# Kernel optimization log

Measured on AMD Instinct MI355X. Metric: run time of the kernel, lower is better.

Reference implementation:

```python
"""Hybrid autoregressive decoder trunk of DEPTH layers.

Each layer:
  1) mixing sub-layer: RMSNorm -> adaLN shift/scale from c -> ONE combined input projection whose
     columns are partitioned into three parallel head groups (Hymba-style):
       A: RWKV-7 time mixing (6 heads x 64, data-dependent decay, generalized delta-rule matrix state)
       B: causal Conformer convolution module (256 channels = 4 groups of 64: GLU -> depthwise conv w=31
          -> LayerNorm over channels -> swish)
       C: multi-head latent attention (6 heads, low-rank q / kv compression, decoupled rotary key)
     group outputs are concatenated (384 + 256 + 384 = D_MIX) -> ONE output projection -> RMSNorm
     -> adaLN gate -> residual add.
  2) channel sub-layer: RMSNorm -> adaLN shift/scale -> squared-ReLU MLP (4*D_MODEL) -> RMSNorm
     -> adaLN gate -> residual add.

Inputs:  x (BATCH, SEQ, D_MODEL) f32, c (BATCH, D_MODEL) f32, positions (BATCH, SEQ) int32,
         per-layer weights stacked along a leading DEPTH axis.
Output:  (BATCH, SEQ, D_MODEL)
"""
import jax, jax.numpy as jnp
from jax import lax

D_MODEL = 1024
BATCH = 4
SEQ = 4096
DEPTH = 2

D_MIX = 1024
RWKV_HEAD_DIM = 64
RWKV_HEADS = 6
RWKV_DIM = 384
W_LORA = 32
A_LORA = 32
G_LORA = 64
RWKV_GN_EPS = 64e-5
CONV_DIM = 256
CONV_WIDTH = 31
LN_EPS = 1e-5
MLA_HEADS = 6
QK_NOPE_DIM = 64
QK_ROPE_DIM = 32
V_HEAD_DIM = 64
MLA_DIM = 384
Q_LORA = 256
KV_LORA = 256
ROPE_THETA = 10000.0
Q_BLOCK = 128
D_FF = 4 * D_MODEL
NORM_EPS = 1e-6

P_RWKV = 3 * RWKV_DIM + W_LORA + A_LORA + G_LORA
P_CONV = 2 * CONV_DIM
P_MLA = Q_LORA + KV_LORA + QK_ROPE_DIM
P_IN = P_RWKV + P_CONV + P_MLA


def rms_norm(x, g):
    xf = x.astype(jnp.float32)
    y = xf * lax.rsqrt(jnp.mean(xf * xf, axis=-1, keepdims=True) + NORM_EPS)
    return (y * g.astype(jnp.float32)).astype(x.dtype)


def layer_norm(x, w, b, eps):
    xf = x.astype(jnp.float32)
    mu = jnp.mean(xf, axis=-1, keepdims=True)
    var = jnp.mean(jnp.square(xf - mu), axis=-1, keepdims=True)
    y = (xf - mu) * lax.rsqrt(var + eps)
    return (y * w.astype(jnp.float32) + b.astype(jnp.float32)).astype(x.dtype)


def rwkv7_step(S, inp):
    r_t, w_t, k_t, v_t, a_t, b_t = inp
    Sa = jnp.einsum('bhvk,bhk->bhv', S, a_t)
    S = S * w_t[:, :, None, :] + Sa[..., None] * b_t[:, :, None, :] + v_t[..., None] * k_t[:, :, None, :]
    y = jnp.einsum('bhvk,bhk->bhv', S, r_t)
    return S, y


def rwkv7_time_mix(p, mu, w0, w2, a0, a2, g2, k_k, k_a, r_k, ln_w, ln_b):
    B, T, _ = p.shape
    H, N = RWKV_HEADS, RWKV_HEAD_DIM
    prev = jnp.pad(p, ((0, 0), (1, 0), (0, 0)))[:, :T]
    z = p + (prev - p) * mu
    cuts = [RWKV_DIM, 2 * RWKV_DIM, 3 * RWKV_DIM, 3 * RWKV_DIM + W_LORA, 3 * RWKV_DIM + W_LORA + A_LORA]
    r, k, v, w_lo, a_lo, g_lo = jnp.split(z, cuts, axis=-1)
    w = -jax.nn.softplus(-(w0 + jnp.tanh(w_lo) @ w2)) - 0.5
    a = jax.nn.sigmoid(a0 + a_lo @ a2)
    g = jax.nn.sigmoid(g_lo) @ g2
    kk = (k * k_k).reshape(B, T, H, N).astype(jnp.float32)
    kk = kk * lax.rsqrt(jnp.maximum(jnp.sum(kk * kk, axis=-1, keepdims=True), 1e-24))
    k = k * (1 + (a - 1) * k_a)

    def heads(t):
        return t.reshape(B, T, H, N).astype(jnp.float32)

    r_h, k_h, v_h, a_h = heads(r), heads(k), heads(v), heads(a)
    decay = jnp.exp(-jnp.exp(heads(w)))

    def tmaj(t):
        return jnp.moveaxis(t, 1, 0)

    xs = (tmaj(r_h), tmaj(decay), tmaj(k_h), tmaj(v_h), tmaj(-kk), tmaj(kk * a_h))
    S0 = jnp.zeros((B, H, N, N), jnp.float32)
    _, y = lax.scan(rwkv7_step, S0, xs)
    y = jnp.moveaxis(y, 0, 1)
    m = jnp.mean(y, axis=-1, keepdims=True)
    var = jnp.mean(jnp.square(y - m), axis=-1, keepdims=True)
    y = ((y - m) * lax.rsqrt(var + RWKV_GN_EPS)).reshape(B, T, RWKV_DIM)
    y = y * ln_w.astype(jnp.float32) + ln_b.astype(jnp.float32)
    bonus = jnp.sum(r_h * k_h * r_k.astype(jnp.float32), axis=-1, keepdims=True) * v_h
    y = y + bonus.reshape(B, T, RWKV_DIM)
    return y.astype(p.dtype) * g


def conformer_conv(p, conv_w, conv_b, ln_w, ln_b):
    u, gt = jnp.split(p, 2, axis=-1)
    h = u * jax.nn.sigmoid(gt)
    h = lax.conv_general_dilated(
        h, conv_w[:, None, :], window_strides=(1,), padding=((CONV_WIDTH - 1, 0),),
        dimension_numbers=('NWC', 'WIO', 'NWC'), feature_group_count=CONV_DIM) + conv_b
    h = layer_norm(h, ln_w, ln_b, LN_EPS)
    return jax.nn.silu(h)


def rope_cos_sin(positions):
    inv_freq = 1.0 / (ROPE_THETA ** (jnp.arange(0, QK_ROPE_DIM, 2, dtype=jnp.float32) / QK_ROPE_DIM))
    ang = positions.astype(jnp.float32)[..., None] * inv_freq
    ang = jnp.concatenate([ang, ang], axis=-1)
    return jnp.cos(ang), jnp.sin(ang)


def apply_rope(x, cos, sin):
    xf = x.astype(jnp.float32)
    x1, x2 = jnp.split(xf, 2, axis=-1)
    rot = jnp.concatenate([-x2, x1], axis=-1)
    return (xf * cos + rot * sin).astype(x.dtype)


def mla_attention(p, positions, q_norm, w_uq, kv_norm, w_ukv):
    B, T, _ = p.shape
    H = MLA_HEADS
    q_c, c_kv, k_pe = jnp.split(p, [Q_LORA, Q_LORA + KV_LORA], axis=-1)
    q = (rms_norm(q_c, q_norm) @ w_uq).reshape(B, T, H, QK_NOPE_DIM + QK_ROPE_DIM)
    q_nope, q_pe = q[..., :QK_NOPE_DIM], q[..., QK_NOPE_DIM:]
    kv = (rms_norm(c_kv, kv_norm) @ w_ukv).reshape(B, T, H, QK_NOPE_DIM + V_HEAD_DIM)
    k_nope, v = kv[..., :QK_NOPE_DIM], kv[..., QK_NOPE_DIM:]
    cos, sin = rope_cos_sin(positions)
    q_pe = apply_rope(q_pe, cos[:, :, None, :], sin[:, :, None, :])
    k_pe = apply_rope(k_pe, cos, sin)
    q = jnp.concatenate([q_nope, q_pe], axis=-1).transpose(0, 2, 1, 3)
    k = jnp.concatenate([k_nope, jnp.broadcast_to(k_pe[:, :, None, :], (B, T, H, QK_ROPE_DIM))],
                        axis=-1).transpose(0, 2, 1, 3)
    v = v.transpose(0, 2, 1, 3)
    scale = (QK_NOPE_DIM + QK_ROPE_DIM) ** -0.5
    outs = []
    for i in range(T // Q_BLOCK):
        qs, ke = i * Q_BLOCK, (i + 1) * Q_BLOCK
        s = jnp.einsum('bhqd,bhkd->bhqk', q[:, :, qs:ke], k[:, :, :ke]).astype(jnp.float32) * scale
        mask = (qs + jnp.arange(Q_BLOCK))[:, None] >= jnp.arange(ke)[None, :]
        s = jnp.where(mask, s, -jnp.inf)
        pr = jax.nn.softmax(s, axis=-1).astype(v.dtype)
        outs.append(jnp.einsum('bhqk,bhkd->bhqd', pr, v[:, :, :ke]))
    o = jnp.concatenate(outs, axis=2)
    return o.transpose(0, 2, 1, 3).reshape(B, T, MLA_DIM)


def setup_inputs(seed: int = 0) -> dict:
    key = jax.random.key(seed)
    keys = iter(jax.random.split(key, 40))
    L, D = DEPTH, D_MODEL
    f32 = jnp.float32

    def normal(shape, scale):
        return scale * jax.random.normal(next(keys), shape, f32)

    def gain(shape):
        return 1.0 + normal(shape, 0.05)

    def uniform(shape, lo, hi):
        return jax.random.uniform(next(keys), shape, f32, lo, hi)

    x = normal((BATCH, SEQ, D), 1.0)
    c = normal((BATCH, D), 1.0)
    offset = jax.random.randint(next(keys), (BATCH, 1), 0, 1024, dtype=jnp.int32)
    positions = offset + jnp.arange(SEQ, dtype=jnp.int32)[None, :]
    return {
        "x": x,
        "c": c,
        "positions": positions,
        "g_pre_mix": gain((L, D)),
        "g_post_mix": gain((L, D)),
        "g_pre_ffn": gain((L, D)),
        "g_post_ffn": gain((L, D)),
        "w_ada": normal((L, D, 6 * D), 0.5 * D ** -0.5),
        "b_ada": normal((L, 6 * D), 0.02),
        "w_in": normal((L, D, P_IN), D ** -0.5),
        "w_out": normal((L, D_MIX, D), D_MIX ** -0.5),
        "rwkv_mu": uniform((L, P_RWKV), 0.0, 1.0),
        "rwkv_w0": uniform((L, RWKV_DIM), -6.0, -1.0),
        "rwkv_w2": normal((L, W_LORA, RWKV_DIM), W_LORA ** -0.5),
        "rwkv_a0": normal((L, RWKV_DIM), 0.5),
        "rwkv_a2": normal((L, A_LORA, RWKV_DIM), A_LORA ** -0.5),
        "rwkv_g2": normal((L, G_LORA, RWKV_DIM), G_LORA ** -0.5),
        "rwkv_k_k": 0.85 + normal((L, RWKV_DIM), 0.05),
        "rwkv_k_a": gain((L, RWKV_DIM)),
        "rwkv_r_k": normal((L, RWKV_HEADS, RWKV_HEAD_DIM), 0.1),
        "rwkv_ln_w": gain((L, RWKV_DIM)),
        "rwkv_ln_b": normal((L, RWKV_DIM), 0.02),
        "conv_w": normal((L, CONV_WIDTH, CONV_DIM), CONV_WIDTH ** -0.5),
        "conv_b": normal((L, CONV_DIM), 0.02),
        "conv_ln_w": gain((L, CONV_DIM)),
        "conv_ln_b": normal((L, CONV_DIM), 0.02),
        "mla_q_norm": gain((L, Q_LORA)),
        "mla_w_uq": normal((L, Q_LORA, MLA_HEADS * (QK_NOPE_DIM + QK_ROPE_DIM)), Q_LORA ** -0.5),
        "mla_kv_norm": gain((L, KV_LORA)),
        "mla_w_ukv": normal((L, KV_LORA, MLA_HEADS * (QK_NOPE_DIM + V_HEAD_DIM)), KV_LORA ** -0.5),
        "w_ff1": normal((L, D, D_FF), D ** -0.5),
        "w_ff2": normal((L, D_FF, D), D_FF ** -0.5),
    }


def reference(x, c, positions, g_pre_mix, g_post_mix, g_pre_ffn, g_post_ffn, w_ada, b_ada,
              w_in, w_out, rwkv_mu, rwkv_w0, rwkv_w2, rwkv_a0, rwkv_a2, rwkv_g2, rwkv_k_k,
              rwkv_k_a, rwkv_r_k, rwkv_ln_w, rwkv_ln_b, conv_w, conv_b, conv_ln_w, conv_ln_b,
              mla_q_norm, mla_w_uq, mla_kv_norm, mla_w_ukv, w_ff1, w_ff2):
    cs = jax.nn.silu(c)
    for l in range(DEPTH):
        mod = (cs @ w_ada[l] + b_ada[l])[:, None, :]
        sh1, sc1, gt1, sh2, sc2, gt2 = jnp.split(mod, 6, axis=-1)

        h = rms_norm(x, g_pre_mix[l]) * (1 + sc1) + sh1
        p = h @ w_in[l]
        p_rwkv, p_conv, p_mla = jnp.split(p, [P_RWKV, P_RWKV + P_CONV], axis=-1)
        y_a = rwkv7_time_mix(p_rwkv, rwkv_mu[l], rwkv_w0[l], rwkv_w2[l], rwkv_a0[l], rwkv_a2[l],
                             rwkv_g2[l], rwkv_k_k[l], rwkv_k_a[l], rwkv_r_k[l], rwkv_ln_w[l], rwkv_ln_b[l])
        y_b = conformer_conv(p_conv, conv_w[l], conv_b[l], conv_ln_w[l], conv_ln_b[l])
        y_c = mla_attention(p_mla, positions, mla_q_norm[l], mla_w_uq[l], mla_kv_norm[l], mla_w_ukv[l])
        y = jnp.concatenate([y_a, y_b, y_c], axis=-1) @ w_out[l]
        x = x + gt1 * rms_norm(y, g_post_mix[l])

        h = rms_norm(x, g_pre_ffn[l]) * (1 + sc2) + sh2
        y = jnp.square(jax.nn.relu(h @ w_ff1[l])) @ w_ff2[l]
        x = x + gt2 * rms_norm(y, g_post_ffn[l])
    return x
```

## Files before the change

kernel.hip:

```cpp
#include <hip/hip_runtime.h>
#include <hip/hip_cooperative_groups.h>
#include <cstdio>
namespace cg = cooperative_groups;

#ifndef SINGLE_LAUNCH
#define SINGLE_LAUNCH 1
#endif

#ifndef PROBE_SPLIT
#define PROBE_SPLIT 0
#endif
#ifndef PROBE_PREP
#define PROBE_PREP 0
#endif
#ifndef PROBE_REP
#define PROBE_REP 0
#endif
#define DI __device__ __forceinline__
typedef unsigned short bf16_t;
using bf16x8 = __attribute__((ext_vector_type(8))) short;
using f32x4 = __attribute__((ext_vector_type(4))) float;
using f32x2 = __attribute__((ext_vector_type(2))) float;

constexpr int T_SEQ = 4096;
// ... 449 lines not shown
    }
    asm volatile("s_waitcnt lgkmcnt(0)" ::: "memory");
    __builtin_amdgcn_s_barrier();
    const int ldo = (EPI == EPI_P) ? 2336 : (EPI == EPI_Y) ? 1024 : 4096;
#pragma unroll
    for (int i = 0; i < 8; ++i) {
      const int id = tid + 256 * i, row = id >> 4, cc = (id & 15) * 8;
      uint4 d = *(const uint4*)(Cs + row * 136 + cc);
      if (EPI != EPI_P || n0 + cc < 2336) *(uint4*)((bf16_t*)out0 + (size_t)(m0 + row) * ldo + n0 + cc) = d;
    }
    return;
  }
  if (false) {
    float* Cf = (float*)smem;
#pragma unroll
    for (int mt = 0; mt < 4; ++mt) {
      const int ml = wm * 64 + mt * 16 + qi;
#pragma unroll
      for (int nt = 0; nt < 4; ++nt) {
        const int nl = wn * 64 + nt * 16 + quad * 4;
        f32x4 v = acc[mt][nt];
        *(float4*)(Cf + ml * 132 + nl) = float4{v[0], v[1], v[2], v[3]};
      }
    }
    asm volatile("s_waitcnt lgkmcnt(0)" ::: "memory");
    __builtin_amdgcn_s_barrier();
#pragma unroll
    for (int i = 0; i < 16; ++i) {
      const int id = tid + 256 * i, row = id >> 5, cc = (id & 31) * 4;
      float4 d = *(const float4*)(Cf + row * 132 + cc);
      *(float4*)((float*)out0 + (size_t)(m0 + row) * 1024 + n0 + cc) = d;
    }
    return;
  }
#pragma unroll
  for (int mt = 0; mt < 4; ++mt) {
    const int ml = wm * 64 + mt * 16 + qi;
    const int m = m0 + ml;
    float r = 1.f;
    if (EPI == EPI_Q || EPI == EPI_KV) r = rs[ml];
#pragma unroll
    for (int nt = 0; nt < 4; ++nt) {
      const int nl = wn * 64 + nt * 16 + quad * 4;
      const int n = n0 + nl;
      f32x4 v = acc[mt][nt];
      if (EPI == EPI_P) {
        if (n < 2336) { uint2 o; o.x = pack2(v[0], v[1]); o.y = pack2(v[2], v[3]); *(uint2*)((bf16_t*)out0 + (size_t)m * 2336 + n) = o; }
      } else if (EPI == EPI_Y) {
        *(float4*)((float*)out0 + (size_t)m * 1024 + n) = float4{v[0], v[1], v[2], v[3]};
      } else if (EPI == EPI_FF1) {
        float a = fmaxf(v[0], 0.f), b = fmaxf(v[1], 0.f), c = fmaxf(v[2], 0.f), d = fmaxf(v[3], 0.f);
        uint2 o; o.x = pack2(a * a, b * b); o.y = pack2(c * c, d * d);
        *(uint2*)((bf16_t*)out0 + (size_t)m * 4096 + n) = o;
      } else if (EPI == EPI_Q) {
        if (n < 576) { uint2 o; o.x = pack2(v[0] * r, v[1] * r); o.y = pack2(v[2] * r, v[3] * r); *(uint2*)((bf16_t*)out0 + (size_t)m * 576 + n) = o; }
      } else if (EPI == EPI_KV) {
        const int h = n0 >> 7, b = m >> 12, t = m & 4095;
        if (nl < 64) {
          uint2 o; o.x = pack2(v[0] * r, v[1] * r); o.y = pack2(v[2] * r, v[3] * r);
          *(uint2*)((bf16_t*)out0 + ((size_t)(b * 6 + h) * 4096 + t) * 64 + nl) = o;
        } else {
          bf16_t* vt = (bf16_t*)out1 + ((size_t)(b * 6 + h) * 64 + (nl - 64)) * 4096 + t;
          vt[0] = f2bf(v[0] * r); vt[4096] = f2bf(v[1] * r); vt[8192] = f2bf(v[2] * r); vt[12288] = f2bf(v[3] * r);
        }
      }
    }
  }
}

template <int EPI>
DI void gemm_phase(const bf16_t* A, int lda, const bf16_t* Bt, int K, int NT, char* smem, void* out0, void* out1) {
  if ((NT & 7) == 0 && gridDim.x == 512) {
    const int xcd = blockIdx.x & 7, j = blockIdx.x >> 3;
    const int nsc = NT >> 3, nsuper = 16 * nsc;
    for (int s = xcd; s < nsuper; s += 8) {
      int sm = s / nsc, sn = s - sm * nsc;
      gemm_tile<EPI>(A, lda, Bt, K, (sm * 8 + (j >> 3)) * 128, (sn * 8 + (j & 7)) * 128, smem, out0, out1);
    }
    return;
  }
  if (gridDim.x == 512) {
    const int xcd = blockIdx.x & 7, j = blockIdx.x >> 3;
    for (int idx = j; idx < 16 * NT; idx += 64) {
      int ml = idx / NT, nt = idx - ml * NT;
      gemm_tile<EPI>(A, lda, Bt, K, (xcd * 16 + ml) * 128, nt * 128, smem, out0, out1);
    }
    return;
  }
  const int total = 128 * NT;
  for (int it = blockIdx.x; it < total; it += gridDim.x) {
    int mt = it / NT, nt = it % NT;
    gemm_tile<EPI>(A, lda, Bt, K, mt * 128, nt * 128, smem, out0, out1);
  }
}

DI float ld_shift(const bf16_t* p, size_t m, int t, int col, float mu) {
  const size_t mp = m - (size_t)(t > 0 ? 1 : 0);
  const bf16_t c16 = p[m * 2336 + col], p16 = p[mp * 2336 + col];
  float cur = bf2f(c16);
  float prev = bf2f(p16);
  prev = (t > 0) ? prev : 0.f;
  return cur + (prev - cur) * mu;
}

DI void prep_rwkv_item(const Params& P, int l, int item, char* smem) {
  bf16_t* ZA = (bf16_t*)smem;
  bf16_t* WB = (bf16_t*)(smem + 17408);
  float* ACC = (float*)smem;
  const bf16_t* p = (const bf16_t*)(P.ws + OFF_P);
  bf16_t* SI = (bf16_t*)(P.ws + OFF_SI);
  bf16_t* ycat = (bf16_t*)(P.ws + OFF_H);
  float* bonus = (float*)(P.ws + OFF_BONUS);
  const int tid = threadIdx.x;
  const int h = item % 6, tt = (item / 6) & 63, b = item / 384;
  const int t0 = tt * 64;
  const float* mu = P.mu + l * 1280;
  __syncthreads();
  {
    const bf16_t* lo = (const bf16_t*)(P.ws + OFF_LORA) + h * 8192;
#pragma unroll
    for (int i = 0; i < 4; ++i) {
      int id = tid + 256 * i; int n = id >> 4, kc = (id & 15) * 8;
      *(uint4*)(WB + n * 136 + kc) = *(const uint4*)(lo + n * 128 + kc);
    }
  }
  const float mu_lo = mu[1152 + (tid & 127)];
#pragma unroll 16
  for (int i = 0; i < 32; ++i) {
    int idx = tid + 256 * i; int tok = idx >> 7, j = idx & 127;
    int t = t0 + tok; size_t m = (size_t)b * 4096 + t;
    float z = ld_shift(p, m, t, 1152 + j, mu_lo);
    const float sg_ = sigmoidf_((j < 32) ? 2.f * z : z);
    z = (j < 32) ? (2.f * sg_ - 1.f) : ((j >= 64) ? sg_ : z);
    ZA[tok * 136 + j] = f2bfh(z);
  }
  __syncthreads();
  const int g = tid >> 6, c = tid & 63, col = h * 64 + c;
  {
    const int qi = c & 15, quad = c >> 4;
    bf16x8 af[4];
#pragma unroll
    for (int ks = 0; ks < 4; ++ks) af[ks] = *(const bf16x8*)(ZA + (g * 16 + qi) * 136 + ks * 32 + quad * 8);
    f32x4 cw[4], ca[4], cg2[4];
#pragma unroll
    for (int nt = 0; nt < 4; ++nt) {
      const bf16_t* wb = WB + (nt * 16 + qi) * 136 + quad * 8;
      bf16x8 b0 = *(const bf16x8*)(wb), b1 = *(const bf16x8*)(wb + 32), b2 = *(const bf16x8*)(wb + 64), b3 = *(const bf16x8*)(wb + 96);
      const f32x4 z4 = {0.f, 0.f, 0.f, 0.f};
      cw[nt] = __builtin_amdgcn_mfma_f32_16x16x32_bf16(af[0], b0, z4, 0, 0, 0);
      ca[nt] = __builtin_amdgcn_mfma_f32_16x16x32_bf16(af[1], b1, z4, 0, 0, 0);
      cg2[nt] = __builtin_amdgcn_mfma_f32_16x16x32_bf16(af[2], b2, z4, 0, 0, 0);
      cg2[nt] = __builtin_amdgcn_mfma_f32_16x16x32_bf16(af[3], b3, cg2[nt], 0, 0, 0);
    }
    __syncthreads();
#pragma unroll
    for (int nt = 0; nt < 4; ++nt)
#pragma unroll
      for (int j = 0; j < 4; ++j) {
        const int o = (g * 16 + quad * 4 + j) * 68 + nt * 16 + qi;
        ACC[o] = cw[nt][j]; ACC[64 * 68 + o] = ca[nt][j]; ACC[2 * 64 * 68 + o] = cg2[nt][j];
      }
    asm volatile("s_waitcnt lgkmcnt(0)" ::: "memory");
  }
  const float w0 = P.w0[l * 384 + col], a0 = P.a0[l * 384 + col], kkw = P.k_k[l * 384 + col], kaw = P.k_a[l * 384 + col];
  const float rkw = P.r_k[l * 384 + col];
  const float mu_r = mu[col], mu_k = mu[384 + col], mu_v = mu[768 + col];
#pragma unroll 1
  for (int sub = 0; sub < 4; ++sub) {
    float accw[4], acca[4], accg[4];
    float rsh[4], ksh[4], vsh[4];
#pragma unroll
    for (int i = 0; i < 4; ++i) {
      int t = t0 + g * 16 + sub * 4 + i; size_t m = (size_t)b * 4096 + t;
      rsh[i] = ld_shift(p, m, t, col, mu_r);
      ksh[i] = ld_shift(p, m, t, 384 + col, mu_k);
      vsh[i] = ld_shift(p, m, t, 768 + col, mu_v);
      const int o = (g * 16 + sub * 4 + i) * 68 + c;
      accw[i] = ACC[o]; acca[i] = ACC[64 * 68 + o]; accg[i] = ACC[2 * 64 * 68 + o];
    }
    bf16_t* stg = (bf16_t*)(smem + 52224) + g * 896;
#pragma unroll
    for (int pr = 0; pr < 2; ++pr) {
      float bonv[2];
#pragma unroll
      for (int tk = 0; tk < 2; ++tk) {
        const int i = pr * 2 + tk;
        int t = t0 + g * 16 + sub * 4 + i; size_t m = (size_t)b * 4096 + t;
        float r = rsh[i], k = ksh[i], v = vsh[i];
        float xw = -(w0 + accw[i]);
        float sp = fmaxf(xw, 0.f) + __logf(1.f + __expf(-fabsf(xw)));
        float wl_ = -sp - 0.5f;
        float delta = 1.f - __expf(-__expf(wl_));
        float a = sigmoidf_(a0 + acca[i]);
        float kk = k * kkw;
        float ss = wave_sum(kk * kk);
        kk *= rsqrtf(fmaxf(ss, 1e-24f));
        float k2 = k * (1.f + (a - 1.f) * kaw);
        float bon = wave_sum(r * k2 * rkw);
        bf16_t* sg = stg + tk * 448 + c;
        sg[0] = f2bfh(delta); sg[64] = f2bfh(k2); sg[128] = f2bfh(-kk); sg[192] = f2bfh(kk * a); sg[256] = f2bfh(r); sg[320] = f2bfh(v);
        sg[384] = f2bfh(accg[i]);
        bonv[tk] = bon;
      }
      asm volatile("s_waitcnt lgkmcnt(0)" ::: "memory");
#pragma unroll
      for (int tk = 0; tk < 2; ++tk) {
        const int i = pr * 2 + tk;
        int t = t0 + g * 16 + sub * 4 + i; size_t m = (size_t)b * 4096 + t;
        if (c < 56) {
          uint4 d = *(const uint4*)(stg + tk * 448 + c * 8);
          bf16_t* dst = (c < 48) ? (SI + ((size_t)(b * 6 + h) * 4096 + t) * 384 + c * 8) : (ycat + m * 1024 + h * 64 + (c - 48) * 8);
          *(uint4*)dst = d;
        }
        if (c == 56) bonus[m * 6 + h] = bonv[tk];
      }
      asm volatile("s_waitcnt lgkmcnt(0)" ::: "memory");
    }
  }
}

DI void prep_conv_item(const Params& P, int l, int item, char* smem) {
  float* cv = (float*)smem;
  const bf16_t* p = (const bf16_t*)(P.ws + OFF_P);
  bf16_t* ycat = (bf16_t*)(P.ws + OFF_H);
  const int tid = threadIdx.x;
  const int b = item >> 7, t0 = (item & 127) * 32;
  __syncthreads();
  {
    const int c = tid;
    float hw[62];
#pragma unroll
    for (int j = 0; j < 62; ++j) {
      int t = t0 - 30 + j;
      const int tc = t < 0 ? 0 : t;
      size_t m = (size_t)b * 4096 + tc;
      float u = bf2f(p[m * 2336 + 1280 + c]);
      float gt = bf2f(p[m * 2336 + 1536 + c]);
      float hv = u * sigmoidf_(gt);
      hw[j] = (t >= 0) ? hv : 0.f;
    }
    float wj[31];
#pragma unroll
    for (int j = 0; j < 31; ++j) wj[j] = P.conv_w[(size_t)l * 31 * 256 + j * 256 + c];
    const float bias = P.conv_b[l * 256 + c];
#pragma unroll
    for (int i = 0; i < 32; ++i) {
      float o = bias;
#pragma unroll
      for (int j = 0; j < 31; ++j) fmac(o, hw[i + j], wj[j]);
      cv[i * 256 + c] = o;
    }
  }
  __syncthreads();
  const int w = tid >> 6, lane = tid & 63;
  float lnw[4], lnb[4];
#pragma unroll
  for (int q = 0; q < 4; ++q) { lnw[q] = P.cln_w[l * 256 + lane + 64 * q]; lnb[q] = P.cln_b[l * 256 + lane + 64 * q]; }
  for (int i = 0; i < 8; ++i) {
    int tok = w * 8 + i;
    float v[4]; float s = 0;
#pragma unroll
    for (int q = 0; q < 4; ++q) { v[q] = cv[tok * 256 + lane + 64 * q]; s += v[q]; }
    float mean = wave_sum(s) * (1.f / 256.f);
    float s2 = 0;
#pragma unroll
    for (int q = 0; q < 4; ++q) { float d = v[q] - mean; s2 += d * d; }
    float rstd = rsqrtf(wave_sum(s2) * (1.f / 256.f) + 1e-5f);
    size_t m = (size_t)b * 4096 + t0 + tok;
#pragma unroll
    for (int q = 0; q < 4; ++q) {
      int c = lane + 64 * q;
      float yv = (v[q] - mean) * rstd * lnw[q] + lnb[q];
      ycat[m * 1024 + 384 + c] = f2bf(yv * sigmoidf_(yv));
    }
  }
}

DI float rope_inv_freq(int i) { return exp2f(-(float)i * (13.287712379549449f / 16.f)); }
DI void fast_sincos(float ang, float& s, float& c) {
  float n = rintf(ang * 0.15915494309189535f);
  float r = fmaf(-n, 6.2831855f, ang);
  r = fmaf(-n, -1.7484555e-7f, r);
  s = __sinf(r); c = __cosf(r);
}

DI void prep_kpe_item(const Params& P, int item) {
  const bf16_t* p = (const bf16_t*)(P.ws + OFF_P);
  bf16_t* kpe = (bf16_t*)(P.ws + OFF_KPE);
  const int tid = threadIdx.x;
#pragma unroll 8
  for (int i = 0; i < 16; ++i) {
    int idx = tid + 256 * i;
    size_t m = (size_t)item * 256 + (idx >> 4); int fi = idx & 15;
    float x1 = bf2f(p[m * 2336 + 2304 + fi]), x2 = bf2f(p[m * 2336 + 2320 + fi]);
    float ang = (float)P.pos[m] * rope_inv_freq(fi);
    float cs, sn; fast_sincos(ang, sn, cs);
    kpe[m * 32 + fi] = f2bf(x1 * cs - x2 * sn);
    kpe[m * 32 + 16 + fi] = f2bf(x2 * cs + x1 * sn);
  }
}

constexpr int SCAN_BUF = 16 * 5 * 64 + 256;

DI void scan_chunk(const float* bb, const float* vb, int kq, float& S0, float& S1, float& S2, float& S3, float& ykeep) {
  float4 decA, kvA, avA, bvA, rvA, decB, kvB, avB, bvB, rvB, decC, kvC, avC, bvC, rvC;
  float vvA, vvB, vvC;
  float4 rprev = {0.f, 0.f, 0.f, 0.f};
#define LDSTEP(X, s)                                                                                      \
  {                                                                                                       \
    const float* bn = bb + (s) * 320;                                                                     \
    dec##X = *(const float4*)(bn + 0 * 64); kv##X = *(const float4*)(bn + 1 * 64);                        \
    av##X = *(const float4*)(bn + 2 * 64); bv##X = *(const float4*)(bn + 3 * 64);                         \
    rv##X = *(const float4*)(bn + 4 * 64); vv##X = vb[(s) * 16];                                          \
  }
#define STEP(s, X, PF)                                                                                    \
  {                                                                                                       \
    if ((s) + 2 < 16) LDSTEP(PF, (s) + 2)                                                                 \
    float sa, yv, t0, t1, t2, t3;                                                                         \
    asm volatile(                                                                                         \
        "v_mul_f32 %4, %0, %10\n\t"                                                                       \
        "v_mul_f32 %5, %0, %26\n\t"                                                                       \
        "v_fmac_f32 %4, %1, %11\n\t"                                                                      \
        "v_fmac_f32 %5, %1, %27\n\t"                                                                      \
        "v_fmac_f32 %4, %2, %12\n\t"                                                                      \
        "v_fmac_f32 %5, %2, %28\n\t"                                                                      \
        "v_fmac_f32 %4, %3, %13\n\t"                                                                      \
        "v_fmac_f32 %5, %3, %29\n\t"                                                                      \
        "v_mul_f32 %6, %0, %14\n\t"                                                                       \
        "v_mul_f32 %7, %1, %15\n\t"                                                                       \
        "v_add_f32_dpp %4, %4, %4 quad_perm:[1,0,3,2] row_mask:0xf bank_mask:0xf bound_ctrl:1\n\t"        \
        "v_add_f32_dpp %5, %5, %5 quad_perm:[1,0,3,2] row_mask:0xf bank_mask:0xf bound_ctrl:1\n\t"        \
        "v_mul_f32 %8, %2, %16\n\t"                                                                       \
        "v_add_f32_dpp %4, %4, %4 quad_perm:[2,3,0,1] row_mask:0xf bank_mask:0xf bound_ctrl:1\n\t"        \
        "v_add_f32_dpp %5, %5, %5 quad_perm:[2,3,0,1] row_mask:0xf bank_mask:0xf bound_ctrl:1\n\t"        \
        "v_mul_f32 %9, %3, %17\n\t"                                                                       \
        "v_add_f32_dpp %4, %4, %4 row_half_mirror row_mask:0xf bank_mask:0xf bound_ctrl:1\n\t"            \
        "v_add_f32_dpp %5, %5, %5 row_half_mirror row_mask:0xf bank_mask:0xf bound_ctrl:1\n\t"            \
        "v_fmac_f32 %6, %30, %18\n\t"                                                                     \
        "v_add_f32_dpp %4, %4, %4 row_mirror row_mask:0xf bank_mask:0xf bound_ctrl:1\n\t"                 \
        "v_add_f32_dpp %5, %5, %5 row_mirror row_mask:0xf bank_mask:0xf bound_ctrl:1\n\t"                 \
        "v_fmac_f32 %7, %30, %19\n\t"                                                                     \
        "v_fmac_f32 %8, %30, %20\n\t"                                                                     \
        "v_fmac_f32 %9, %30, %21\n\t"                                                                     \
        "v_fma_f32 %0, %4, %22, %6\n\t"                                                                   \
        "v_fma_f32 %1, %4, %23, %7\n\t"                                                                   \
        "v_fma_f32 %2, %4, %24, %8\n\t"                                                                   \
        "v_fma_f32 %3, %4, %25, %9\n\t"                                                                   \
        : "+v"(S0), "+v"(S1), "+v"(S2), "+v"(S3), "=&v"(sa), "=&v"(yv), "=&v"(t0), "=&v"(t1), "=&v"(t2), "=&v"(t3) \
        : "v"(av##X.x), "v"(av##X.y), "v"(av##X.z), "v"(av##X.w),                                         \
          "v"(dec##X.x), "v"(dec##X.y), "v"(dec##X.z), "v"(dec##X.w),                                     \
          "v"(kv##X.x), "v"(kv##X.y), "v"(kv##X.z), "v"(kv##X.w),                                         \
          "v"(bv##X.x), "v"(bv##X.y), "v"(bv##X.z), "v"(bv##X.w),                                         \
          "v"(rprev.x), "v"(rprev.y), "v"(rprev.z), "v"(rprev.w), "v"(vv##X));                            \
    if ((s) > 0) ykeep = (kq == (s) - 1) ? yv : ykeep;                                                    \
    rprev = rv##X;                                                                                        \
  }
  LDSTEP(A, 0) LDSTEP(B, 1)
  STEP(0, A, C) STEP(1, B, A) STEP(2, C, B) STEP(3, A, C) STEP(4, B, A) STEP(5, C, B)
  STEP(6, A, C) STEP(7, B, A) STEP(8, C, B) STEP(9, A, C) STEP(10, B, A) STEP(11, C, B)
  STEP(12, A, C) STEP(13, B, A) STEP(14, C, B) STEP(15, A, C)
#undef STEP
#undef LDSTEP
  {
    float yv = S0 * rprev.x;
    yv = fmaf(S1, rprev.y, yv); yv = fmaf(S2, rprev.z, yv); yv = fmaf(S3, rprev.w, yv);
    yv = allreduce16(yv);
    ykeep = (kq == 15) ? yv : ykeep;
  }
}

DI void scan_store8(float* d, uint4 r, int mode) {
  float f0 = bflo(r.x), f1 = bfhi(r.x), f2 = bflo(r.y), f3 = bfhi(r.y);
  float f4 = bflo(r.z), f5 = bfhi(r.z), f6 = bflo(r.w), f7 = bfhi(r.w);
  if (mode == 2) { f0 = 1.f - f0; f1 = 1.f - f1; f2 = 1.f - f2; f3 = 1.f - f3; f4 = 1.f - f4; f5 = 1.f - f5; f6 = 1.f - f6; f7 = 1.f - f7; }
  if (mode) { *(float4*)d = float4{f0, f1, f2, f3}; *(float4*)(d + 4) = float4{f4, f5, f6, f7}; }
}

DI void scan_item(const Params& P, int item, char* smem) {
  float* buf = (float*)smem;
  const int tid = threadIdx.x;
  const int qr = item & 3, h = (item >> 2) % 6, b = item / 24;
  const bf16_t* SI = (const bf16_t*)(P.ws + OFF_SI) + (size_t)(b * 6 + h) * 4096 * 384;
  float* yraw = (float*)(P.ws + OFF_YRAW) + (size_t)b * 4096 * 1168 + h * 64 + qr * 16;
  const int kq = tid & 15, rowl = tid >> 4;
  int off0, off1, off2, md0, md1, md2;
#define SCAN_CONST(i, OFF, MD)                                                           \
  {                                                                                      \
    int e = (tid + 256 * (i)) * 8; int step = e / 384; int within = e - step * 384;      \
    int vec = within >> 6, c0 = within & 63;                                             \
    if (vec < 5) { OFF = (step * 5 + vec) * 64 + c0; MD = (vec == 0) ? 2 : 1; }          \
    else if ((c0 >> 4) == qr) { OFF = 5120 + step * 16 + (c0 & 15); MD = 1; }            \
    else { OFF = 0; MD = 0; }                                                            \
  }
  SCAN_CONST(0, off0, md0) SCAN_CONST(1, off1, md1) SCAN_CONST(2, off2, md2)
#undef SCAN_CONST
  const bf16_t* sp = SI + tid * 8;
  uint4 a0, a1, a2, b0, b1, b2, c0, c1, c2, d0, d1, d2;
#define SLOAD(ch, R0, R1, R2) { const bf16_t* q_ = sp + (size_t)(ch) * 6144; R0 = *(const uint4*)q_; R1 = *(const uint4*)(q_ + 2048); R2 = *(const uint4*)(q_ + 4096); }
#define SSTORE(bi, R0, R1, R2) { float* d_ = buf + (bi) * SCAN_BUF; scan_store8(d_ + off0, R0, md0); scan_store8(d_ + off1, R1, md1); scan_store8(d_ + off2, R2, md2); }
#define LBAR { asm volatile("s_waitcnt lgkmcnt(0)" ::: "memory"); __builtin_amdgcn_s_barrier(); }
  __syncthreads();
  SLOAD(0, a0, a1, a2) SLOAD(1, b0, b1, b2) SLOAD(2, c0, c1, c2) SLOAD(3, d0, d1, d2)
  SSTORE(0, a0, a1, a2)
  LBAR
  float S0 = 0.f, S1 = 0.f, S2 = 0.f, S3 = 0.f;
  const float* bb0 = buf + kq * 4;
  const float* bb1 = buf + SCAN_BUF + kq * 4;
  const float* vb0 = buf + 5120 + rowl;
  const float* vb1 = buf + SCAN_BUF + 5120 + rowl;
  float* yp = yraw + (size_t)kq * 1168 + rowl;
  for (int ch = 0; ch < 256; ch += 4) {
    float yk;
    const int n4 = (ch + 4 < 256) ? ch + 4 : 255, n5 = (ch + 5 < 256) ? ch + 5 : 255;
    const int n6 = (ch + 6 < 256) ? ch + 6 : 255, n7 = (ch + 7 < 256) ? ch + 7 : 255;
    yk = 0.f; scan_chunk(bb0, vb0, kq, S0, S1, S2, S3, yk);
    yp[(size_t)(ch + 0) * 16 * 1168] = yk;
    SSTORE(1, b0, b1, b2) SLOAD(n4, a0, a1, a2) LBAR
    yk = 0.f; scan_chunk(bb1, vb1, kq, S0, S1, S2, S3, yk);
    yp[(size_t)(ch + 1) * 16 * 1168] = yk;
    SSTORE(0, c0, c1, c2) SLOAD(n5, b0, b1, b2) LBAR
    yk = 0.f; scan_chunk(bb0, vb0, kq, S0, S1, S2, S3, yk);
    yp[(size_t)(ch + 2) * 16 * 1168] = yk;
    SSTORE(1, d0, d1, d2) SLOAD(n6, c0, c1, c2) LBAR
    yk = 0.f; scan_chunk(bb1, vb1, kq, S0, S1, S2, S3, yk);
    yp[(size_t)(ch + 3) * 16 * 1168] = yk;
    SSTORE(0, a0, a1, a2) SLOAD(n7, d0, d1, d2) LBAR
  }
#undef SLOAD
#undef SSTORE
#undef LBAR
}

DI void load_q(const int* __restrict__ pos, const bf16_t* __restrict__ Q, int b, int h, int t, int quad, float qscale,
               bf16x8& f0, bf16x8& f1, bf16x8& f2) {
  const bf16_t* qrow = Q + ((size_t)b * 4096 + t) * 576 + h * 96;
  {
    uint4 v = *(const uint4*)(qrow + quad * 8);
    uint4 o;
    o.x = pack2(bflo(v.x) * qscale, bfhi(v.x) * qscale); o.y = pack2(bflo(v.y) * qscale, bfhi(v.y) * qscale);
    o.z = pack2(bflo(v.z) * qscale, bfhi(v.z) * qscale); o.w = pack2(bflo(v.w) * qscale, bfhi(v.w) * qscale);
    f0 = __builtin_bit_cast(bf16x8, o);
  }
  {
    uint4 v = *(const uint4*)(qrow + 32 + quad * 8);
    uint4 o;
    o.x = pack2(bflo(v.x) * qscale, bfhi(v.x) * qscale); o.y = pack2(bflo(v.y) * qscale, bfhi(v.y) * qscale);
    o.z = pack2(bflo(v.z) * qscale, bfhi(v.z) * qscale); o.w = pack2(bflo(v.w) * qscale, bfhi(v.w) * qscale);
    f1 = __builtin_bit_cast(bf16x8, o);
  }
  {
    uint4 v = *(const uint4*)(qrow + 64 + quad * 8);
    uint4 u = *(const uint4*)(qrow + 64 + (quad ^ 2) * 8);
    const float posf = (float)pos[(size_t)b * 4096 + t];
    const float sgn = (quad < 2) ? -1.f : 1.f;
    const int fb = (quad & 1) * 8;
    uint4 o;
#define ROPE2(dst, vs, us, j0)                                                                 \
    {                                                                                          \
      float c0, s0, c1, s1;                                                                    \
      fast_sincos(posf * rope_inv_freq(fb + (j0)), s0, c0);                                    \
      fast_sincos(posf * rope_inv_freq(fb + (j0) + 1), s1, c1);                                \
      dst = pack2((bflo(vs) * c0 + sgn * bflo(us) * s0) * qscale, (bfhi(vs) * c1 + sgn * bfhi(us) * s1) * qscale); \
    }
    ROPE2(o.x, v.x, u.x, 0) ROPE2(o.y, v.y, u.y, 2) ROPE2(o.z, v.z, u.z, 4) ROPE2(o.w, v.w, u.w, 6)
#undef ROPE2
    f2 = __builtin_bit_cast(bf16x8, o);
  }
}

DI void attn_item(const Params& P, int item, char* smem) {
  bf16_t* Ks = (bf16_t*)smem;
  bf16_t* Vs = Ks + 2 * 64 * 104;
  const int tid = threadIdx.x, lane = tid & 63, w = tid >> 6, qi = lane & 15, quad = lane >> 4;
  const int qb = 31 - item / 24, bh = item % 24, b = bh / 6, h = bh % 6;
  const bf16_t* Q = (const bf16_t*)(P.ws + OFF_Q);
  const bf16_t* Kn = (const bf16_t*)(P.ws + OFF_KN) + (size_t)bh * 4096 * 64;
  const bf16_t* Kpe = (const bf16_t*)(P.ws + OFF_KPE) + (size_t)b * 4096 * 32;
  const bf16_t* Vt = (const bf16_t*)(P.ws + OFF_VT) + (size_t)bh * 64 * 4096;
  bf16_t* ycat = (bf16_t*)(P.ws + OFF_H);
  const int q0 = qb * 128 + w * 32;
  const float qscale = 0.10206207261596575f * 1.4426950408889634f;
  __syncthreads();
  bf16x8 qfA0, qfA1, qfA2, qfB0, qfB1, qfB2;
  load_q(P.pos, Q, b, h, q0 + qi, quad, qscale, qfA0, qfA1, qfA2);
  load_q(P.pos, Q, b, h, q0 + 16 + qi, quad, qscale, qfB0, qfB1, qfB2);
  f32x4 oacc[4][2];
#pragma unroll
  for (int i = 0; i < 4; ++i) { oacc[i][0] = f32x4{0.f, 0.f, 0.f, 0.f}; oacc[i][1] = f32x4{0.f, 0.f, 0.f, 0.f}; }
  float mrun[2] = {-1e30f, -1e30f}, lrun[2] = {0.f, 0.f};
  const int nkt = (qb + 1) * 2;
  uint4 rk0, rk1, rk2, rv0, rv1;
  const int a_r0 = tid >> 3, a_c0 = (tid & 7) * 8;
  const int a_r2 = tid >> 2, a_c2 = (tid & 3) * 8;
#define ALOAD(kt)                                                                         \
  {                                                                                       \
    rk0 = *(const uint4*)(Kn + ((size_t)(kt) * 64 + a_r0) * 64 + a_c0);                   \
    rk1 = *(const uint4*)(Kn + ((size_t)(kt) * 64 + a_r0 + 32) * 64 + a_c0);              \
    rv0 = *(const uint4*)(Vt + (size_t)a_r0 * 4096 + (kt) * 64 + a_c0);                   \
    rv1 = *(const uint4*)(Vt + (size_t)(a_r0 + 32) * 4096 + (kt) * 64 + a_c0);            \
    rk2 = *(const uint4*)(Kpe + ((size_t)(kt) * 64 + a_r2) * 32 + a_c2);                  \
  }
#define ASTORE(bi)                                                                        \
  {                                                                                       \
    *(uint4*)(Ks + ((bi) * 64 + a_r0) * 104 + a_c0) = rk0;                                \
    *(uint4*)(Ks + ((bi) * 64 + a_r0 + 32) * 104 + a_c0) = rk1;                           \
    *(uint4*)(Vs + ((bi) * 64 + a_r0) * 72 + a_c0) = rv0;                                 \
    *(uint4*)(Vs + ((bi) * 64 + a_r0 + 32) * 72 + a_c0) = rv1;                            \
    *(uint4*)(Ks + ((bi) * 64 + a_r2) * 104 + 64 + a_c2) = rk2;                           \
  }
  ALOAD(0);
  ASTORE(0);
  __syncthreads();
  for (int kt = 0; kt < nkt; ++kt) {
    const int cur = kt & 1;
    if (kt + 1 < nkt) ALOAD(kt + 1);
    if (kt * 64 <= q0 + 31) {
      const bf16_t* ks_ = Ks + cur * 64 * 104;
      const bf16_t* vs_ = Vs + cur * 64 * 72;
      f32x4 st[4][2];
#pragma unroll
      for (int i = 0; i < 4; ++i) { st[i][0] = f32x4{0.f, 0.f, 0.f, 0.f}; st[i][1] = f32x4{0.f, 0.f, 0.f, 0.f}; }
#define QK_STEP(ks, QA, QB)                                                                          \
      _Pragma("unroll") for (int kti = 0; kti < 4; ++kti) {                                          \
        bf16x8 kf = *(const bf16x8*)(ks_ + (kti * 16 + qi) * 104 + (ks) * 32 + quad * 8);           \
        st[kti][0] = __builtin_amdgcn_mfma_f32_16x16x32_bf16(kf, QA, st[kti][0], 0, 0, 0);           \
        st[kti][1] = __builtin_amdgcn_mfma_f32_16x16x32_bf16(kf, QB, st[kti][1], 0, 0, 0);           \
      }
      QK_STEP(0, qfA0, qfB0)
      QK_STEP(1, qfA1, qfB1)
      QK_STEP(2, qfA2, qfB2)
#undef QK_STEP
      const bool need_mask = (kt * 64 + 63 > q0);
#pragma unroll
      for (int qt = 0; qt < 2; ++qt) {
        const int qq = q0 + qt * 16 + qi;
        if (need_mask) {
#pragma unroll
          for (int kti = 0; kti < 4; ++kti)
#pragma unroll
            for (int j = 0; j < 4; ++j) {
              int key = kt * 64 + kti * 16 + quad * 4 + j;
              if (key > qq) st[kti][qt][j] = -1e30f;
            }
        }
        float mx = -1e30f;
#pragma unroll
        for (int kti = 0; kti < 4; ++kti)
#pragma unroll
          for (int j = 0; j < 4; ++j) mx = fmaxf(mx, st[kti][qt][j]);
        mx = fmaxf(mx, __shfl_xor(mx, 16));
        mx = fmaxf(mx, __shfl_xor(mx, 32));
        const float mnew = fmaxf(mrun[qt], mx);
        const float alpha = exp2f(mrun[qt] - mnew);
        float ls = 0.f;
#pragma unroll
        for (int kti = 0; kti < 4; ++kti)
#pragma unroll
          for (int j = 0; j < 4; ++j) { float pv = exp2f(st[kti][qt][j] - mnew); st[kti][qt][j] = pv; ls += pv; }
        lrun[qt] = lrun[qt] * alpha + ls;
        mrun[qt] = mnew;
#pragma unroll
        for (int d = 0; d < 4; ++d) { oacc[d][qt][0] *= alpha; oacc[d][qt][1] *= alpha; oacc[d][qt][2] *= alpha; oacc[d][qt][3] *= alpha; }
      }
#pragma unroll
      for (int k2 = 0; k2 < 2; ++k2) {
        bf16x8 pf[2];
#pragma unroll
        for (int qt = 0; qt < 2; ++qt) {
          uint4 o;
          o.x = pack2(st[k2 * 2][qt][0], st[k2 * 2][qt][1]); o.y = pack2(st[k2 * 2][qt][2], st[k2 * 2][qt][3]);
          o.z = pack2(st[k2 * 2 + 1][qt][0], st[k2 * 2 + 1][qt][1]); o.w = pack2(st[k2 * 2 + 1][qt][2], st[k2 * 2 + 1][qt][3]);
          pf[qt] = __builtin_bit_cast(bf16x8, o);
        }
#pragma unroll
        for (int d = 0; d < 4; ++d) {
          const bf16_t* vp = vs_ + (d * 16 + qi) * 72 + k2 * 32 + quad * 4;
          uint2 lo = *(const uint2*)vp, hi = *(const uint2*)(vp + 16);
          uint4 vv; vv.x = lo.x; vv.y = lo.y; vv.z = hi.x; vv.w = hi.y;
          bf16x8 vf = __builtin_bit_cast(bf16x8, vv);
          oacc[d][0] = __builtin_amdgcn_mfma_f32_16x16x32_bf16(vf, pf[0], oacc[d][0], 0, 0, 0);
          oacc[d][1] = __builtin_amdgcn_mfma_f32_16x16x32_bf16(vf, pf[1], oacc[d][1], 0, 0, 0);
        }
      }
    }
    if (kt + 1 < nkt) ASTORE(cur ^ 1);
    __syncthreads();
  }
#undef ALOAD
#undef ASTORE
#pragma unroll
  for (int qt = 0; qt < 2; ++qt) {
    float l = lrun[qt];
    l += __shfl_xor(l, 16);
    l += __shfl_xor(l, 32);
    const float inv = 1.f / l;
    const size_t m = (size_t)b * 4096 + q0 + qt * 16 + qi;
#pragma unroll
    for (int d = 0; d < 4; ++d) {
      uint2 o; o.x = pack2(oacc[d][qt][0] * inv, oacc[d][qt][1] * inv); o.y = pack2(oacc[d][qt][2] * inv, oacc[d][qt][3] * inv);
      *(uint2*)(ycat + m * 1024 + 640 + h * 64 + d * 16 + quad * 4) = o;
    }
  }
}

DI void post_phase(const Params& P, int l) {
  const float* yraw = (const float*)(P.ws + OFF_YRAW);
  const bf16_t* SI = (const bf16_t*)(P.ws + OFF_SI);
  const float* bonus = (const float*)(P.ws + OFF_BONUS);
  bf16_t* ycat = (bf16_t*)(P.ws + OFF_H);
  const int lane = threadIdx.x & 63, w = threadIdx.x >> 6;
  float lnw[6], lnb[6];
#pragma unroll
  for (int h = 0; h < 6; ++h) { lnw[h] = P.rln_w[l * 384 + h * 64 + lane]; lnb[h] = P.rln_b[l * 384 + h * 64 + lane]; }
  for (int m = blockIdx.x * 4 + w; m < 16384; m += gridDim.x * 4) {
    const int b = m >> 12, t = m & 4095;
    float y[6], v[6], g[6], bo[6];
#pragma unroll
    for (int h = 0; h < 6; ++h) {
      y[h] = yraw[(size_t)m * 1168 + h * 64 + lane];
      v[h] = bf2f(SI[((size_t)(b * 6 + h) * 4096 + t) * 384 + 320 + lane]);
      g[h] = bf2f(ycat[(size_t)m * 1024 + h * 64 + lane]);
      bo[h] = bonus[(size_t)m * 6 + h];
    }
#pragma unroll
    for (int h = 0; h < 6; ++h) {
      float mean = wave_sum(y[h]) * (1.f / 64.f);
      float d = y[h] - mean;
      float var = wave_sum(d * d) * (1.f / 64.f);
      float yn = d * rsqrtf(var + 64e-5f) * lnw[h] + lnb[h];
      float o = (yn + bo[h] * v[h]) * g[h];
      ycat[(size_t)m * 1024 + h * 64 + lane] = f2bfh(o);
    }
  }
}

template <int PH>
DI void run_phase(const Params& P, char* smem, int* s_item, const XcdBarrier& xb) {
  char* ws = P.ws;
  float* mod = (float*)(ws + OFF_MOD);
  int* cnt = (int*)(ws + OFF_CNT);
  bf16_t* Hb = (bf16_t*)(ws + OFF_H);
  if (PH == 0) {
    if (blockIdx.x == 0 && threadIdx.x < 64) cnt[threadIdx.x] = 0;
    mod_items(P, smem);
    convert_layer(P, 0, smem);
    return;
  }
  if (PH == NPHASE - 1) {
    const float* m1 = mod + (size_t)(1 * 4) * 6144;
    row_pass(P.out, (const bf16_t*)(ws + OFF_Y), m1 + 5 * 1024, P.g_post_ffn + 1024, P.out, nullptr, nullptr, nullptr, nullptr);
    return;
  }
  constexpr int l = (PH - 1) / 9, sub = (PH - 1) % 9;
  const float* ml = mod + (size_t)(l * 4) * 6144;
  if (sub == 0) {
    if (l == 0) {
      row_pass(P.x, nullptr, nullptr, nullptr, nullptr, P.g_pre_mix, ml + 1024, ml, Hb);
    } else {
      convert_layer(P, l, smem);
      const float* mp = mod + (size_t)((l - 1) * 4) * 6144;
      row_pass(P.out, (const bf16_t*)(ws + OFF_Y), mp + 5 * 1024, P.g_post_ffn + (l - 1) * 1024, P.out,
               P.g_pre_mix + l * 1024, ml + 1024, ml, Hb);
    }
  } else if (sub == 1) {
    for (int rep = 0; rep < 1 + ((PROBE_REP >> 0) & 1); ++rep)
    gemm_phase<EPI_P>(Hb, 1024, (const bf16_t*)(ws + OFF_WIN), 1024, 19, smem, ws + OFF_P, nullptr);
  } else if (sub == 2) {
    for (int i = blockIdx.x; i < 1536; i += gridDim.x) prep_rwkv_item(P, l, i, smem);
  } else if (sub == 3) {
    const int NS = 96, G = gridDim.x;
    unsigned* sub_ctr = (unsigned*)&cnt[8 + l];
    if (G >= 2 * NS) {
      if ((int)blockIdx.x < NS) {
        __builtin_amdgcn_s_setprio(3);
        scan_item(P, blockIdx.x, smem);
        __builtin_amdgcn_s_setprio(0);
        sub_barrier_wait(sub_ctr, (unsigned)(G - NS));
      } else {
        const int G2 = G - NS, b2 = blockIdx.x - NS;
        for (int i = b2; i < 768; i += G2)
          gemm_tile<EPI_KV>((const bf16_t*)(ws + OFF_P) + 2048, 2336, (const bf16_t*)(ws + OFF_WUKV), 256, (i / 6) * 128, (i % 6) * 128, smem, ws + OFF_KN, ws + OFF_VT);
        int bid = (b2 + G2 - (768 % G2)) % G2;
        for (int i = bid; i < 640; i += G2)
          gemm_tile<EPI_Q>((const bf16_t*)(ws + OFF_P) + 1792, 2336, (const bf16_t*)(ws + OFF_WUQ), 256, (i / 5) * 128, (i % 5) * 128, smem, ws + OFF_Q, nullptr);
        bid = (b2 + G2 - ((768 + 640) % G2)) % G2;
        for (int i = bid; i < 512; i += G2) prep_conv_item(P, l, i, smem);
        bid = (b2 + G2 - ((768 + 640 + 512) % G2)) % G2;
        for (int i = bid; i < 64; i += G2) prep_kpe_item(P, i);
        sub_barrier(sub_ctr, (unsigned)G2);
      }
    } else {
      for (int i = blockIdx.x; i < 768; i += G)
        gemm_tile<EPI_KV>((const bf16_t*)(ws + OFF_P) + 2048, 2336, (const bf16_t*)(ws + OFF_WUKV), 256, (i / 6) * 128, (i % 6) * 128, smem, ws + OFF_KN, ws + OFF_VT);
      for (int i = blockIdx.x; i < 640; i += G)
        gemm_tile<EPI_Q>((const bf16_t*)(ws + OFF_P) + 1792, 2336, (const bf16_t*)(ws + OFF_WUQ), 256, (i / 5) * 128, (i % 5) * 128, smem, ws + OFF_Q, nullptr);
      for (int i = blockIdx.x; i < 512; i += G) prep_conv_item(P, l, i, smem);
      for (int i = blockIdx.x; i < 64; i += G) prep_kpe_item(P, i);
      for (int it = blockIdx.x; it < NS; it += G) scan_item(P, it, smem);
      xcd_barrier(xb);
    }
    while (true) {
      __syncthreads();
      if (threadIdx.x == 0) *s_item = atomicAdd(&cnt[l], 1);
      __syncthreads();
      int item = *s_item;
      if (item >= 768) break;
      attn_item(P, item, smem);
    }
  } else if (sub == 4) {
    post_phase(P, l);
  } else if (sub == 5) {
    for (int rep = 0; rep < 1 + ((PROBE_REP >> 3) & 1); ++rep)
    gemm_phase<EPI_Y>(Hb, 1024, (const bf16_t*)(ws + OFF_WOUT), 1024, 8, smem, ws + OFF_Y, nullptr);
  } else if (sub == 6) {
    const float* xs = (l == 0) ? P.x : P.out;
    row_pass(xs, (const bf16_t*)(ws + OFF_Y), ml + 2 * 1024, P.g_post_mix + l * 1024, P.out,
             P.g_pre_ffn + l * 1024, ml + 4 * 1024, ml + 3 * 1024, Hb);
  } else if (sub == 7) {
    for (int rep = 0; rep < 1 + ((PROBE_REP >> 4) & 1); ++rep)
    gemm_phase<EPI_FF1>(Hb, 1024, (const bf16_t*)(ws + OFF_WFF1), 1024, 32, smem, ws + OFF_HID, nullptr);
  } else if (sub == 8) {
    for (int rep = 0; rep < 1 + ((PROBE_REP >> 5) & 1); ++rep)
    gemm_phase<EPI_Y>((const bf16_t*)(ws + OFF_HID), 4096, (const bf16_t*)(ws + OFF_WFF2), 4096, 8, smem, ws + OFF_Y, nullptr);
  }
}

__global__ void __launch_bounds__(256, 2) fwd_kernel(Params P, int ph_begin, int ph_end, int use_cg) {
  __shared__ __attribute__((aligned(16))) char smem[74752];
  __shared__ int s_item;
  __shared__ uint4 xb_words;
// ... 45 lines not shown
```

Baseline: 2.363 ms.

## Triple-buffer RWKV scan LDS chunks and preload next chunk's first steps

The RWKV-7 scan moves from double-buffered to triple-buffered LDS staging. The store of the chunk after next is issued before computing the current chunk, so a single barrier per chunk replaces the store-then-barrier pattern. The first two steps of the next chunk are also read from LDS during the tail of the current chunk, hiding LDS latency at chunk boundaries. This costs more LDS (a third buffer) and extra registers for the preread state, which could lower occupancy or cause spills.

Result: no change. 2.326 ms (-1.5%).

```diff
diff --git a/kernel.hip b/kernel.hip
--- a/kernel.hip
+++ b/kernel.hip
@@ -775,9 +775,19 @@
 
 constexpr int SCAN_BUF = 16 * 5 * 64 + 256;
 
-DI void scan_chunk(const float* bb, const float* vb, int kq, float& S0, float& S1, float& S2, float& S3, float& ykeep) {
-  float4 decA, kvA, avA, bvA, rvA, decB, kvB, avB, bvB, rvB, decC, kvC, avC, bvC, rvC;
-  float vvA, vvB, vvC;
+struct ScanPre { float4 d0, k0, a0, b0, r0, d1, k1, a1, b1, r1; float v0, v1; };
+DI void scan_preread(ScanPre& p, const float* bb, const float* vb) {
+  p.d0 = *(const float4*)(bb + 0 * 64); p.k0 = *(const float4*)(bb + 1 * 64); p.a0 = *(const float4*)(bb + 2 * 64);
+  p.b0 = *(const float4*)(bb + 3 * 64); p.r0 = *(const float4*)(bb + 4 * 64); p.v0 = vb[0];
+  p.d1 = *(const float4*)(bb + 320 + 0 * 64); p.k1 = *(const float4*)(bb + 320 + 1 * 64); p.a1 = *(const float4*)(bb + 320 + 2 * 64);
+  p.b1 = *(const float4*)(bb + 320 + 3 * 64); p.r1 = *(const float4*)(bb + 320 + 4 * 64); p.v1 = vb[16];
+}
+DI void scan_chunk(const float* bb, const float* vb, const float* bbn, const float* vbn, ScanPre& pre, int kq,
+                   float& S0, float& S1, float& S2, float& S3, float& ykeep) {
+  float4 decA = pre.d0, kvA = pre.k0, avA = pre.a0, bvA = pre.b0, rvA = pre.r0;
+  float4 decB = pre.d1, kvB = pre.k1, avB = pre.a1, bvB = pre.b1, rvB = pre.r1;
+  float4 decC, kvC, avC, bvC, rvC;
+  float vvA = pre.v0, vvB = pre.v1, vvC;
   float4 rprev = {0.f, 0.f, 0.f, 0.f};
 #define LDSTEP(X, s)                                                                                      \
   {                                                                                                       \
@@ -828,10 +838,12 @@
     if ((s) > 0) ykeep = (kq == (s) - 1) ? yv : ykeep;                                                    \
     rprev = rv##X;                                                                                        \
   }
-  LDSTEP(A, 0) LDSTEP(B, 1)
   STEP(0, A, C) STEP(1, B, A) STEP(2, C, B) STEP(3, A, C) STEP(4, B, A) STEP(5, C, B)
   STEP(6, A, C) STEP(7, B, A) STEP(8, C, B) STEP(9, A, C) STEP(10, B, A) STEP(11, C, B)
-  STEP(12, A, C) STEP(13, B, A) STEP(14, C, B) STEP(15, A, C)
+  STEP(12, A, C) STEP(13, B, A)
+  scan_preread(pre, bbn, vbn);
+  __builtin_amdgcn_sched_barrier(0);
+  STEP(14, C, B) STEP(15, A, C)
 #undef STEP
 #undef LDSTEP
   {
@@ -868,37 +880,44 @@
   SCAN_CONST(0, off0, md0) SCAN_CONST(1, off1, md1) SCAN_CONST(2, off2, md2)
 #undef SCAN_CONST
   const bf16_t* sp = SI + tid * 8;
-  uint4 a0, a1, a2, b0, b1, b2, c0, c1, c2, d0, d1, d2;
+  uint4 a0, a1, a2, b0, b1, b2, c0, c1, c2;
 #define SLOAD(ch, R0, R1, R2) { const bf16_t* q_ = sp + (size_t)(ch) * 6144; R0 = *(const uint4*)q_; R1 = *(const uint4*)(q_ + 2048); R2 = *(const uint4*)(q_ + 4096); }
 #define SSTORE(bi, R0, R1, R2) { float* d_ = buf + (bi) * SCAN_BUF; scan_store8(d_ + off0, R0, md0); scan_store8(d_ + off1, R1, md1); scan_store8(d_ + off2, R2, md2); }
 #define LBAR { asm volatile("s_waitcnt lgkmcnt(0)" ::: "memory"); __builtin_amdgcn_s_barrier(); }
-  __syncthreads();
-  SLOAD(0, a0, a1, a2) SLOAD(1, b0, b1, b2) SLOAD(2, c0, c1, c2) SLOAD(3, d0, d1, d2)
-  SSTORE(0, a0, a1, a2)
+#define CL(x) (((x) < 256) ? (x) : 255)
+  __syncthreads();
+  SLOAD(0, a0, a1, a2) SLOAD(1, b0, b1, b2) SLOAD(2, c0, c1, c2)
+  SSTORE(0, a0, a1, a2) SSTORE(1, b0, b1, b2)
+  SLOAD(3, a0, a1, a2) SLOAD(4, b0, b1, b2)
   LBAR
   float S0 = 0.f, S1 = 0.f, S2 = 0.f, S3 = 0.f;
   const float* bb0 = buf + kq * 4;
   const float* bb1 = buf + SCAN_BUF + kq * 4;
+  const float* bb2 = buf + 2 * SCAN_BUF + kq * 4;
   const float* vb0 = buf + 5120 + rowl;
   const float* vb1 = buf + SCAN_BUF + 5120 + rowl;
+  const float* vb2 = buf + 2 * SCAN_BUF + 5120 + rowl;
   float* yp = yraw + (size_t)kq * 1168 + rowl;
-  for (int ch = 0; ch < 256; ch += 4) {
-    float yk;
-    const int n4 = (ch + 4 < 256) ? ch + 4 : 255, n5 = (ch + 5 < 256) ? ch + 5 : 255;
-    const int n6 = (ch + 6 < 256) ? ch + 6 : 255, n7 = (ch + 7 < 256) ? ch + 7 : 255;
-    yk = 0.f; scan_chunk(bb0, vb0, kq, S0, S1, S2, S3, yk);
+  ScanPre pre;
+  scan_preread(pre, bb0, vb0);
+  float yk;
+  for (int ch = 0; ch < 255; ch += 3) {
+    SSTORE(2, c0, c1, c2) SLOAD(CL(ch + 5), c0, c1, c2)
+    yk = 0.f; scan_chunk(bb0, vb0, bb1, vb1, pre, kq, S0, S1, S2, S3, yk);
     yp[(size_t)(ch + 0) * 16 * 1168] = yk;
-    SSTORE(1, b0, b1, b2) SLOAD(n4, a0, a1, a2) LBAR
-    yk = 0.f; scan_chunk(bb1, vb1, kq, S0, S1, S2, S3, yk);
+    LBAR
+    SSTORE(0, a0, a1, a2) SLOAD(CL(ch + 6), a0, a1, a2)
+    yk = 0.f; scan_chunk(bb1, vb1, bb2, vb2, pre, kq, S0, S1, S2, S3, yk);
     yp[(size_t)(ch + 1) * 16 * 1168] = yk;
-    SSTORE(0, c0, c1, c2) SLOAD(n5, b0, b1, b2) LBAR
-    yk = 0.f; scan_chunk(bb0, vb0, kq, S0, S1, S2, S3, yk);
+    LBAR
+    SSTORE(1, b0, b1, b2) SLOAD(CL(ch + 7), b0, b1, b2)
+    yk = 0.f; scan_chunk(bb2, vb2, bb0, vb0, pre, kq, S0, S1, S2, S3, yk);
     yp[(size_t)(ch + 2) * 16 * 1168] = yk;
-    SSTORE(1, d0, d1, d2) SLOAD(n6, c0, c1, c2) LBAR
-    yk = 0.f; scan_chunk(bb1, vb1, kq, S0, S1, S2, S3, yk);
-    yp[(size_t)(ch + 3) * 16 * 1168] = yk;
-    SSTORE(0, a0, a1, a2) SLOAD(n7, d0, d1, d2) LBAR
-  }
+    LBAR
+  }
+  yk = 0.f; scan_chunk(bb0, vb0, bb1, vb1, pre, kq, S0, S1, S2, S3, yk);
+  yp[(size_t)255 * 16 * 1168] = yk;
+#undef CL
 #undef SLOAD
 #undef SSTORE
 #undef LBAR
```
